# Kernel tuning notes

Hardware: AMD Instinct MI355X
Metric: run time of the kernel (lower is better)

The kernel has to match this reference:

```python
"""Hybrid conditioned decoder trunk: DEPTH layers, each
  macaron half-step SwiGLU FFN -> parallel hybrid token mixer -> macaron half-step SwiGLU FFN,
every sub-layer pre-RMSNorm + adaLN (shift, scale, gate) from a per-sequence vector c.
The hybrid mixer runs, on the same normalised input, (A) causal dilated sliding-window
attention (LongNet mixture of dilations, QK-norm, NoPE) and (B) a gated DeltaNet with short
causal convolutions, from ONE combined input projection; each branch is projected to
D_MODEL, merged by per-channel sigmoid gates, then ONE output projection.
Inputs: x (BATCH, SEQ, D_MODEL), c (BATCH, D_MODEL), per-layer parameters stacked on a
leading DEPTH axis. Output: (BATCH, SEQ, D_MODEL).
"""
import jax, jax.numpy as jnp
from jax import lax
import numpy as np

D_MODEL = 1024
BATCH = 8
SEQ = 2048
DEPTH = 4

ATT_HEAD_DIM = 64
ATT_HEADS_PER_GROUP = D_MODEL // 256
DILATED_GROUPS = ((128, 1), (512, 4), (2048, 16))
N_GROUPS = len(DILATED_GROUPS)
ATT_WIDTH = N_GROUPS * ATT_HEADS_PER_GROUP * ATT_HEAD_DIM
ATT_OUT_WIDTH = ATT_HEADS_PER_GROUP * ATT_HEAD_DIM
ATT_BLOCK = 128

DN_HEAD_DIM = 128
DN_HEADS = D_MODEL // DN_HEAD_DIM
DN_WIDTH = DN_HEADS * DN_HEAD_DIM
CONV_WIDTH = 4
DN_CHUNK = 64

D_FF = 2816
EPS = 1e-6
N_ADA = 9

OFF_DN_QKV = 3 * ATT_WIDTH
OFF_DN_GATE = OFF_DN_QKV + 3 * DN_WIDTH
OFF_DN_A = OFF_DN_GATE + DN_WIDTH
OFF_DN_B = OFF_DN_A + DN_HEADS
OFF_MERGE = OFF_DN_B + DN_HEADS
N_IN = OFF_MERGE + 2 * D_MODEL


def rms_norm(x, g):
    xf = x.astype(jnp.float32)
    y = xf * lax.rsqrt(jnp.mean(xf * xf, axis=-1, keepdims=True) + EPS)
    return (y * g.astype(jnp.float32)).astype(x.dtype)


def l2_norm(x):
    xf = x.astype(jnp.float32)
    return xf * lax.rsqrt(jnp.sum(xf * xf, axis=-1, keepdims=True) + EPS)


def modulate(h, shift, scale):
    return h * (1.0 + scale[:, None, :]) + shift[:, None, :]


def swiglu(h, w_up, w_down):
    gate, up = jnp.split(h @ w_up, 2, axis=-1)
    return (jax.nn.silu(gate) * up) @ w_down


def dilated_group_attention(q, k, v, window, dilation):
    """Causal strided window: query t reads t, t-d, ..., t-window.
    q, k, v: (B, T, H, hd). Returns o (B, T, H, hd) f32 and log-sum-exp (B, T, H) f32."""
    B, T, H, hd = q.shape
    L = T // dilation
    w_sub = window // dilation
    Lp = -(-L // ATT_BLOCK) * ATT_BLOCK
    nb = Lp // ATT_BLOCK

    def to_blocks(t):
        t = t.reshape(B, L, dilation, H, hd).transpose(0, 2, 1, 3, 4)
        t = jnp.pad(t, ((0, 0), (0, 0), (0, Lp - L), (0, 0), (0, 0)))
        return t.reshape(B, dilation, nb, ATT_BLOCK, H, hd)

    qb, kb, vb = to_blocks(q), to_blocks(k), to_blocks(v)

    def with_prev(t):
        prev = jnp.pad(t, ((0, 0), (0, 0), (1, 0), (0, 0), (0, 0), (0, 0)))[:, :, :-1]
        return jnp.concatenate([prev, t], axis=3)

    kk, vv = with_prev(kb), with_prev(vb)
    s = jnp.einsum('bgnqhd,bgnkhd->bgnhqk', qb, kk,
                   preferred_element_type=jnp.float32) * (ATT_HEAD_DIM ** -0.5)
    qi = jnp.arange(ATT_BLOCK)[:, None]
    kj = jnp.arange(2 * ATT_BLOCK)[None, :]
    dist = ATT_BLOCK + qi - kj
    blk = jnp.arange(nb)[:, None, None]
    valid = (dist >= 0) & (dist <= w_sub) & ((blk > 0) | (kj >= ATT_BLOCK))
    s = jnp.where(valid[None, None, :, None], s, -jnp.inf)
    m = jnp.max(s, axis=-1, keepdims=True)
    p = jnp.exp(s - m)
    denom = jnp.sum(p, axis=-1, keepdims=True)
    o = jnp.einsum('bgnhqk,bgnkhd->bgnqhd', p / denom, vv.astype(jnp.float32))
    lse = (m + jnp.log(denom))[..., 0].transpose(0, 1, 2, 4, 3)
    o = o.reshape(B, dilation, Lp, H, hd)[:, :, :L].transpose(0, 2, 1, 3, 4).reshape(B, T, H, hd)
    lse = lse.reshape(B, dilation, Lp, H)[:, :, :L].transpose(0, 2, 1, 3).reshape(B, T, H)
    return o, lse


def causal_depthwise_conv(x, w):
    """x: (B, T, C), w: (CONV_WIDTH, C); tap CONV_WIDTH-1 multiplies the current token."""
    T = x.shape[1]
    xp = jnp.pad(x, ((0, 0), (CONV_WIDTH - 1, 0), (0, 0)))
    return sum(xp[:, i:i + T] * w[i] for i in range(CONV_WIDTH))


def chunk_gated_delta_rule(q, k, v, g, beta):
    """S_t = a_t (I - b_t k_t k_t^T) S_{t-1} + b_t k_t v_t^T, o_t = S_t^T q_t, a_t = exp(g_t).
    q, k: (B, T, H, dk), v: (B, T, H, dv), g, beta: (B, T, H); all f32. Returns (B, T, H, dv)."""
    B, T, H, dk = q.shape
    dv = v.shape[-1]
    C = DN_CHUNK
    N = T // C

    def chunks(t):
        t = t.reshape(B, N, C, H, *t.shape[3:])
        return jnp.moveaxis(t, 3, 2)

    q, k, v, g, beta = chunks(q), chunks(k), chunks(v), chunks(g), chunks(beta)
    gc = jnp.cumsum(g, axis=-1)
    tril = jnp.tril(jnp.ones((C, C), dtype=bool))
    strict = tril & ~jnp.eye(C, dtype=bool)
    diff = gc[..., :, None] - gc[..., None, :]
    ldec = jnp.where(tril, jnp.exp(jnp.where(tril, diff, 0.0)), 0.0)
    kb = k * beta[..., None]
    vb = v * beta[..., None]
    a_mat = jnp.where(strict, jnp.einsum('bnhid,bnhjd->bnhij', kb, k) * ldec, 0.0)
    eye = jnp.broadcast_to(jnp.eye(C, dtype=jnp.float32), a_mat.shape)
    t_inv = lax.linalg.triangular_solve(eye + a_mat, eye, left_side=True, lower=True)
    u = jnp.einsum('bnhij,bnhjd->bnhid', t_inv, vb)
    w = jnp.einsum('bnhij,bnhjd->bnhid', t_inv, kb * jnp.exp(gc)[..., None])
    attn_intra = jnp.where(tril, jnp.einsum('bnhid,bnhjd->bnhij', q, k) * ldec, 0.0)
    q_dec = q * jnp.exp(gc)[..., None]
    k_dec = k * jnp.exp(gc[..., -1:] - gc)[..., None]
    g_last = jnp.exp(gc[..., -1])

    def step(S, inp):
        w_c, u_c, qd_c, kd_c, a_c, gl_c = inp
        v_new = u_c - jnp.einsum('bhcd,bhde->bhce', w_c, S)
        o = jnp.einsum('bhcd,bhde->bhce', qd_c, S) + jnp.einsum('bhij,bhje->bhie', a_c, v_new)
        S = S * gl_c[..., None, None] + jnp.einsum('bhcd,bhce->bhde', kd_c, v_new)
        return S, o

    xs = tuple(jnp.moveaxis(t, 1, 0) for t in (w, u, q_dec, k_dec, attn_intra, g_last))
    S0 = jnp.zeros((B, H, dk, dv), jnp.float32)
    _, o = lax.scan(step, S0, xs)
    return o.transpose(1, 0, 3, 2, 4).reshape(B, T, H, dv)


def hybrid_mixer(h, w_in, q_norm, k_norm, conv_w, a_log, dt_bias, dn_norm,
                 w_proj_att, w_proj_dn, w_out):
    B, T, _ = h.shape
    z = h @ w_in
    qkv = z[..., :OFF_DN_QKV].reshape(B, T, 3, N_GROUPS, ATT_HEADS_PER_GROUP, ATT_HEAD_DIM)
    q = rms_norm(qkv[:, :, 0], q_norm)
    k = rms_norm(qkv[:, :, 1], k_norm)
    v = qkv[:, :, 2]
    outs, lses = [], []
    for gi, (window, dilation) in enumerate(DILATED_GROUPS):
        o, lse = dilated_group_attention(q[:, :, gi], k[:, :, gi], v[:, :, gi], window, dilation)
        outs.append(o)
        lses.append(lse)
    wts = jax.nn.softmax(jnp.stack(lses), axis=0)
    y_att = jnp.sum(wts[..., None] * jnp.stack(outs), axis=0)
    y_att = y_att.reshape(B, T, ATT_OUT_WIDTH).astype(h.dtype) @ w_proj_att
    dn_qkv = jax.nn.silu(causal_depthwise_conv(z[..., OFF_DN_QKV:OFF_DN_GATE], conv_w))
    dq, dk, dv = jnp.split(dn_qkv, 3, axis=-1)
    dq = l2_norm(dq.reshape(B, T, DN_HEADS, DN_HEAD_DIM)) * (DN_HEAD_DIM ** -0.5)
    dk = l2_norm(dk.reshape(B, T, DN_HEADS, DN_HEAD_DIM))
    dv = dv.reshape(B, T, DN_HEADS, DN_HEAD_DIM).astype(jnp.float32)
    a_in = z[..., OFF_DN_A:OFF_DN_B].astype(jnp.float32)
    b_in = z[..., OFF_DN_B:OFF_MERGE].astype(jnp.float32)
    g_log = -jnp.exp(a_log.astype(jnp.float32)) * jax.nn.softplus(a_in + dt_bias.astype(jnp.float32))
    beta = jax.nn.sigmoid(b_in)
    o_dn = chunk_gated_delta_rule(dq, dk, dv, g_log, beta)
    out_gate = z[..., OFF_DN_GATE:OFF_DN_A].reshape(B, T, DN_HEADS, DN_HEAD_DIM).astype(jnp.float32)
    o_dn = rms_norm(o_dn, dn_norm) * jax.nn.silu(out_gate)
    y_dn = o_dn.reshape(B, T, DN_WIDTH).astype(h.dtype) @ w_proj_dn
    g_att, g_dn = jnp.split(jax.nn.sigmoid(z[..., OFF_MERGE:]), 2, axis=-1)
    return (g_att * y_att + g_dn * y_dn) @ w_out


def setup_inputs(seed: int = 0) -> dict:
    key = jax.random.key(seed)
    ks = iter(jax.random.split(key, 32))

    def nrm(shape, scale):
        return jax.random.normal(next(ks), shape, jnp.float32) * scale

    def gain(shape):
        return 1.0 + nrm(shape, 0.05)

    L, D = DEPTH, D_MODEL
    x = nrm((BATCH, SEQ, D), 1.0)
    c = nrm((BATCH, D), 1.0)
    ada_w = nrm((L, D, N_ADA * D), 0.02)
    ada_b = nrm((L, N_ADA * D), 0.1)
    norm_ff1 = gain((L, D))
    ffn1_w_up = nrm((L, D, 2 * D_FF), D ** -0.5)
    ffn1_w_down = nrm((L, D_FF, D), D_FF ** -0.5)
    norm_mix = gain((L, D))
    w_in = nrm((L, D, N_IN), D ** -0.5)
    q_norm = gain((L, ATT_HEAD_DIM))
    k_norm = gain((L, ATT_HEAD_DIM))
    conv_w = nrm((L, CONV_WIDTH, 3 * DN_WIDTH), CONV_WIDTH ** -0.5)
    a_log = jnp.log(jax.random.uniform(next(ks), (L, DN_HEADS), jnp.float32, 1.0, 16.0))
    dt = jnp.exp(jax.random.uniform(next(ks), (L, DN_HEADS), jnp.float32,
                                    float(np.log(1e-3)), float(np.log(1e-1))))
    dt_bias = jnp.log(jnp.expm1(dt))
    dn_norm = gain((L, DN_HEAD_DIM))
    w_proj_att = nrm((L, ATT_OUT_WIDTH, D), ATT_OUT_WIDTH ** -0.5)
    w_proj_dn = nrm((L, DN_WIDTH, D), DN_WIDTH ** -0.5)
    w_out = nrm((L, D, D), D ** -0.5)
    norm_ff2 = gain((L, D))
    ffn2_w_up = nrm((L, D, 2 * D_FF), D ** -0.5)
    ffn2_w_down = nrm((L, D_FF, D), D_FF ** -0.5)
    return {"x": x, "c": c, "ada_w": ada_w, "ada_b": ada_b,
            "norm_ff1": norm_ff1, "ffn1_w_up": ffn1_w_up, "ffn1_w_down": ffn1_w_down,
            "norm_mix": norm_mix, "w_in": w_in, "q_norm": q_norm, "k_norm": k_norm,
            "conv_w": conv_w, "a_log": a_log, "dt_bias": dt_bias, "dn_norm": dn_norm,
            "w_proj_att": w_proj_att, "w_proj_dn": w_proj_dn, "w_out": w_out,
            "norm_ff2": norm_ff2, "ffn2_w_up": ffn2_w_up, "ffn2_w_down": ffn2_w_down}


def reference(x, c, ada_w, ada_b, norm_ff1, ffn1_w_up, ffn1_w_down, norm_mix, w_in,
              q_norm, k_norm, conv_w, a_log, dt_bias, dn_norm, w_proj_att, w_proj_dn,
              w_out, norm_ff2, ffn2_w_up, ffn2_w_down):
    c_act = jax.nn.silu(c)
    for l in range(DEPTH):
        mod = c_act @ ada_w[l] + ada_b[l]
        (sh1, sc1, gt1, sh2, sc2, gt2, sh3, sc3, gt3) = jnp.split(mod, N_ADA, axis=-1)
        h = modulate(rms_norm(x, norm_ff1[l]), sh1, sc1)
        x = x + 0.5 * gt1[:, None, :] * swiglu(h, ffn1_w_up[l], ffn1_w_down[l])
        h = modulate(rms_norm(x, norm_mix[l]), sh2, sc2)
        x = x + gt2[:, None, :] * hybrid_mixer(h, w_in[l], q_norm[l], k_norm[l], conv_w[l],
                                                a_log[l], dt_bias[l], dn_norm[l],
                                                w_proj_att[l], w_proj_dn[l], w_out[l])
        h = modulate(rms_norm(x, norm_ff2[l]), sh3, sc3)
        x = x + 0.5 * gt3[:, None, :] * swiglu(h, ffn2_w_up[l], ffn2_w_down[l])
    return x
```

## Files before the change

kernel.hip:

```cpp
#include <hip/hip_runtime.h>
#include <hip/hip_cooperative_groups.h>
#include <cstdio>
#include <cstdint>
namespace cg = cooperative_groups;

typedef unsigned short bf16_t;
typedef short bf16x8 __attribute__((ext_vector_type(8)));
typedef short s16x4 __attribute__((ext_vector_type(4)));
typedef float f32x4 __attribute__((ext_vector_type(4)));
typedef float f32x16 __attribute__((ext_vector_type(16)));
typedef unsigned u32x4 __attribute__((ext_vector_type(4)));
typedef unsigned u32x2 __attribute__((ext_vector_type(2)));

#define DI __device__ __forceinline__
#define MFMA16(a, b, c) __builtin_amdgcn_mfma_f32_16x16x32_bf16((a), (b), (c), 0, 0, 0)
#define MFMA32(a, b, c) __builtin_amdgcn_mfma_f32_32x32x16_bf16((a), (b), (c), 0, 0, 0)

constexpr int DM = 1024, NB = 8, SEQ = 2048, MTOK = NB * SEQ, DFF = 2816, DEPTH = 4;
constexpr int ZLD = 3072;
constexpr int NINP = 8704;
constexpr int Z_DNGATE = 0, Z_MERGE = 1024;
constexpr int LDS_BYTES = 147456;
constexpr int VLDS = 73728;
constexpr int LROW = 144;
// ... 160 lines not shown
  STG_B(1, 0, 1); STG_A(1, 0, 1); STG_B(1, 1, 1);
  WAIT_V(6); BAR;
#pragma unroll 1
  for (int t = 0; t < nt - 2; t += 2) {
    LDB(B0, 0, 0); SCHED; LDA(0, 0); STG_A(1, 1, t + 1);
    WAIT_L(8); BAR; WAIT_L(0); MMA(0, 0, B0); BAR; SCHED;
    LDB(B1, 0, 1); STG_B(0, 0, t + 2);
    BAR; WAIT_L(0); MMA(0, 1, B1); BAR;
    LDA(0, 1); STG_A(0, 0, t + 2);
    BAR; WAIT_L(0); MMA(1, 0, B0); BAR; SCHED;
    STG_B(0, 1, t + 2);
    WAIT_V(6); BAR; MMA(1, 1, B1); BAR;
    LDB(B0, 1, 0); SCHED; LDA(1, 0); STG_A(0, 1, t + 2);
    WAIT_L(8); BAR; WAIT_L(0); MMA(0, 0, B0); BAR; SCHED;
    LDB(B1, 1, 1); STG_B(1, 0, t + 3);
    BAR; WAIT_L(0); MMA(0, 1, B1); BAR;
    LDA(1, 1); STG_A(1, 0, t + 3);
    BAR; WAIT_L(0); MMA(1, 0, B0); BAR; SCHED;
    STG_B(1, 1, t + 3);
    WAIT_V(6); BAR; MMA(1, 1, B1); BAR;
  }
  { LDB(B0, 0, 0); LDA(0, 0); STG_A(1, 1, nt - 1);
    BAR; WAIT_L(0); MMA(0, 0, B0); BAR;
    LDB(B1, 0, 1); BAR; WAIT_L(0); MMA(0, 1, B1); BAR;
    LDA(0, 1); WAIT_V(4); BAR; WAIT_L(0); MMA(1, 0, B0); MMA(1, 1, B1); BAR; }
  { LDB(B0, 1, 0); LDA(1, 0); WAIT_V(2); BAR; WAIT_L(0); MMA(0, 0, B0); BAR;
    LDB(B1, 1, 1); WAIT_V(0); BAR; WAIT_L(0); MMA(0, 1, B1); BAR;
    LDA(1, 1); BAR; WAIT_L(0); MMA(1, 0, B0); MMA(1, 1, B1); BAR; }
  if (wr == 0) BAR;
#undef STG_A
#undef STG_B
#undef LDA
#undef LDB
#undef MMA
#undef WAIT_V
#undef WAIT_L
#undef BAR
#undef SCHED
}

DI void tile_decode(int t, int& mt, int& nt) {
  const int xcd = t & 7, local = t >> 3;
  mt = 8 * xcd + (local & 7); nt = local >> 3;
}
template <int MH> DI void zero_acc(f32x4 (&acc)[MH][4]) {
#pragma unroll
  for (int m = 0; m < MH; ++m)
#pragma unroll
    for (int n = 0; n < 4; ++n) acc[m][n] = (f32x4){0.f, 0.f, 0.f, 0.f};
}
#define GEMM_IDS const int tid = real_tid(), lane = tid & 63, wid = tid >> 6, wr = wid >> 2, wc = wid & 3, fr = lane & 15, fq = lane >> 4
#define GEMM_IDS_AGAIN const int tid = real_tid(), lane = tid & 63, wid = tid >> 6, wr = wid >> 2, wc = wid & 3, fr = lane & 15, fq = lane >> 4; (void)lane; (void)wr; (void)wc
#define EROW(m) ((size_t)mt * 256 + ((m) >> 2) * 128 + wr * 64 + ((m) & 3) * 16 + fr)
#define ECOL(n) (nt * 256 + wc * 32 + ((n) & 1) * 16 + ((n) >> 1) * 128 + fq * 4)

template <int MH> DI void up_epilogue(const Params& p, const f32x4 (&acc)[MH][4], int mt, int half, int nt, int wr, int wc, int fr, int fq) {
#pragma unroll
  for (int m = 0; m < MH; ++m) {
    const size_t row = (size_t)mt * 256 + (MH == 8 ? (m >> 2) : half) * 128 + wr * 64 + (m & 3) * 16 + fr;
#pragma unroll
    for (int n = 0; n < 2; ++n) {
      const int hc = nt * 128 + wc * 32 + n * 16 + fq * 4;
      float o[4];
#pragma unroll
      for (int j = 0; j < 4; ++j) { const float g = acc[m][n][j], u = acc[m][n + 2][j]; o[j] = siluf_(g) * u; }
      u32x2 w; w[0] = pk2(o[0], o[1]); w[1] = pk2(o[2], o[3]);
      *(u32x2*)(WSB(p, hidden) + row * DFF + hc) = w;
    }
  }
}
DI void tail_decode(int bid, int nfull, int& mt, int& nt, int& half) { tile_decode(nfull + ((bid >> 4) << 3) + (bid & 7), mt, nt); half = (bid >> 3) & 1; }

DI void gemm_up_phase(const Params& p, const bf16_t* Bt, char* lds) {
  GEMM_IDS; (void)lane;
  constexpr int NT = 22, NFULL = (64 * NT / 256) * 256;
  for (int t = real_bid(); t < 64 * NT; t += gridDim.x) {
    int mt, nt; tile_decode(t, mt, nt);
    f32x4 acc[8][4]; zero_acc(acc);
    gemm_core(WSB(p, h) + (size_t)mt * 256 * DM, DM, Bt + (size_t)nt * 256 * DM, DM, DM, acc, lds);
    GEMM_IDS_AGAIN;
    up_epilogue<8>(p, acc, mt, 0, nt, wr, wc, fr, fq);
  }
}

DI void gemm_res_phase(const Params& p, const bf16_t* A, int K, const bf16_t* Bt, const float* gate, float coef, char* lds) {
  GEMM_IDS; (void)lane;
  constexpr int NT = 4;
  for (int t = real_bid(); t < 64 * NT; t += gridDim.x) {
    int mt, nt; tile_decode(t, mt, nt);
    f32x4 acc[8][4]; zero_acc(acc);
    gemm_core(A + (size_t)mt * 256 * K, K, Bt + (size_t)nt * 256 * K, K, K, acc, lds);
    GEMM_IDS_AGAIN;
    const int b = mt >> 3;
#pragma unroll
    for (int n = 0; n < 4; ++n) {
      const int col = ECOL(n);
      const f32x4 gv = *(const f32x4*)(gate + (size_t)b * 9216 + col);
#pragma unroll
      for (int m = 0; m < 8; ++m) {
        float* xp = p.out + EROW(m) * DM + col;
        f32x4 xv = *(const f32x4*)xp;
        xv = xv + (gv * acc[m][n]) * coef;
        *(f32x4*)xp = xv;
        if (m & 1) __builtin_amdgcn_sched_barrier(0);
      }
    }
  }
}

template <int MH> DI void in_epilogue(const Params& p, const f32x4 (&acc)[MH][4], int mt, int half, int nt, int wr, int wc, int fr, int fq) {
  if (nt < 9) {
#pragma unroll
    for (int n = 0; n < 4; ++n) {
      const int col = ECOL(n), sq = col / 768, rem = col - sq * 768, g = rem >> 8, hh = (rem >> 6) & 3, dd = rem & 63;
      const int sh = (g == 0) ? 0 : (g == 1 ? 2 : 4);
#pragma unroll
      for (int m = 0; m < MH; ++m) {
        const size_t row = (size_t)mt * 256 + (MH == 8 ? (m >> 2) : half) * 128 + wr * 64 + (m & 3) * 16 + fr;
        const int b = (int)(row >> 11), t = (int)(row & 2047);
        const int ridx = ((t & ((1 << sh) - 1)) << (11 - sh)) + (t >> sh);
        u32x2 w; w[0] = pk2(acc[m][n][0], acc[m][n][1]); w[1] = pk2(acc[m][n][2], acc[m][n][3]);
        *(u32x2*)(WSB(p, zatt) + ((size_t)((((b * 3 + sq) * 3 + g) * 4 + hh) * 2048 + ridx)) * 64 + dd) = w;
      }
    }
  } else if (nt < 21) {
#pragma unroll
    for (int n = 0; n < 4; ++n) {
      const int c = ECOL(n) - 2304, seg = c >> 10, hd = (c >> 7) & 7, cc = c & 127;
#pragma unroll
      for (int m = 0; m < MH; ++m) {
        const size_t row = (size_t)mt * 256 + (MH == 8 ? (m >> 2) : half) * 128 + wr * 64 + (m & 3) * 16 + fr;
        const int b = (int)(row >> 11), t = (int)(row & 2047);
        u32x2 w; w[0] = pk2(acc[m][n][0], acc[m][n][1]); w[1] = pk2(acc[m][n][2], acc[m][n][3]);
        *(u32x2*)(WSB(p, zdn) + ((size_t)(((b * 8 + hd) * 3 + seg) * 2048 + t)) * 128 + cc) = w;
      }
    }
  } else if (nt < 33) {
#pragma unroll
    for (int m = 0; m < MH; ++m) {
      const size_t row = (size_t)mt * 256 + (MH == 8 ? (m >> 2) : half) * 128 + wr * 64 + (m & 3) * 16 + fr;
#pragma unroll
      for (int n = 0; n < 4; ++n) {
        u32x2 w; w[0] = pk2(acc[m][n][0], acc[m][n][1]); w[1] = pk2(acc[m][n][2], acc[m][n][3]);
        *(u32x2*)(WSB(p, z) + row * ZLD + (ECOL(n) - 5376)) = w;
      }
    }
  } else if (wc == 0) {
#pragma unroll
    for (int m = 0; m < MH; ++m) *(f32x4*)(WSF(p, ab) + ((size_t)mt * 256 + (MH == 8 ? (m >> 2) : half) * 128 + wr * 64 + (m & 3) * 16 + fr) * 16 + fq * 4) = acc[m][0];
  }
}
DI void gemm_in_phase(const Params& p, const bf16_t* Win, char* lds) {
  GEMM_IDS; (void)lane;
  constexpr int NT = 34, NFULL = (64 * NT / 256) * 256;
  for (int t = real_bid(); t < 64 * NT; t += gridDim.x) {
    int mt, nt; tile_decode(t, mt, nt);
    f32x4 acc[8][4]; zero_acc(acc);
    gemm_core(WSB(p, h) + (size_t)mt * 256 * DM, DM, Win + (size_t)nt * 256 * DM, DM, DM, acc, lds);
    GEMM_IDS_AGAIN;
    in_epilogue<8>(p, acc, mt, 0, nt, wr, wc, fr, fq);
  }
}

DI void gemm_proj_phase(const Params& p, const bf16_t* Wpa, const bf16_t* Wpd, char* lds) {
  GEMM_IDS; (void)lane;
  constexpr int NT = 4;
  for (int t = real_bid(); t < 64 * NT; t += gridDim.x) {
    int mt, nt; tile_decode(t, mt, nt);
    f32x4 acc[8][4]; zero_acc(acc);
    gemm_core(WSB(p, yatt) + (size_t)mt * 256 * 256, 256, Wpa + (size_t)nt * 256 * 256, 256, 256, acc, lds);
    GEMM_IDS_AGAIN;
#pragma unroll
    for (int m = 0; m < 8; ++m) {
      const size_t row = EROW(m);
#pragma unroll
      for (int n = 0; n < 4; ++n) {
        const int col = ECOL(n);
        const u32x2 gz = *(const u32x2*)(WSB(p, z) + row * ZLD + Z_MERGE + col);
        const float o0 = sigmoidf_(bflo(gz[0])) * acc[m][n][0], o1 = sigmoidf_(bfhi(gz[0])) * acc[m][n][1];
        const float o2 = sigmoidf_(bflo(gz[1])) * acc[m][n][2], o3 = sigmoidf_(bfhi(gz[1])) * acc[m][n][3];
        u32x2 w; w[0] = pk2(o0, o1); w[1] = pk2(o2, o3);
        *(u32x2*)(WSB(p, mrg) + row * DM + col) = w;
      }
      __builtin_amdgcn_sched_barrier(0);
    }
  }
  for (int t = real_bid(); t < 64 * NT; t += gridDim.x) {
    int mt, nt; tile_decode(t, mt, nt);
    f32x4 acc[8][4]; zero_acc(acc);
    gemm_core(WSB(p, odn) + (size_t)mt * 256 * DM, DM, Wpd + (size_t)nt * 256 * DM, DM, DM, acc, lds);
    GEMM_IDS_AGAIN;
#pragma unroll
    for (int m = 0; m < 8; ++m) {
      const size_t row = EROW(m);
#pragma unroll
      for (int n = 0; n < 4; ++n) {
        const int col = ECOL(n);
        const u32x2 gz = *(const u32x2*)(WSB(p, z) + row * ZLD + Z_MERGE + DM + col);
        const u32x2 pv = *(const u32x2*)(WSB(p, mrg) + row * DM + col);
        const float o0 = bflo(pv[0]) + sigmoidf_(bflo(gz[0])) * acc[m][n][0], o1 = bfhi(pv[0]) + sigmoidf_(bfhi(gz[0])) * acc[m][n][1];
        const float o2 = bflo(pv[1]) + sigmoidf_(bflo(gz[1])) * acc[m][n][2], o3 = bfhi(pv[1]) + sigmoidf_(bfhi(gz[1])) * acc[m][n][3];
        u32x2 w; w[0] = pk2(o0, o1); w[1] = pk2(o2, o3);
        *(u32x2*)(WSB(p, mrg) + row * DM + col) = w;
      }
      __builtin_amdgcn_sched_barrier(0);
    }
  }
}

DI void convert_matrix(const float* __restrict__ src, int ldsrc, bf16_t* __restrict__ dst, int K, int ncoltiles, int kind, char* lds, int start, int stride) {
  float* tl = (float*)lds;
  const int tid = opaque_tid();
  const int nkt = K >> 6;
  const int nitems = ncoltiles * nkt;
  for (int it = start; it < nitems; it += stride) {
    const int ct = it / nkt, kt = it - ct * nkt;
    int srccol0 = ct * 64, nvalid = 64;
    if (kind == 1) { const int T = ct >> 2, q = ct & 3; srccol0 = (q >> 1) * DFF + T * 128 + (q & 1) * 64; }
    else if (kind == 2) {
      if (ct < 100) srccol0 = ct * 64;
      else if (ct < 132) srccol0 = 6416 + (ct - 100) * 64;
      else if (ct == 132) { srccol0 = 6400; nvalid = 16; }
      else { srccol0 = 0; nvalid = 0; }
    }
    const int r = tid >> 4, c4 = (tid & 15) * 4;
#pragma unroll
    for (int ps = 0; ps < 4; ++ps) {
      const int kk = r + 16 * ps;
      f32x4 v = (f32x4){0.f, 0.f, 0.f, 0.f};
      if (c4 < nvalid) v = *(const f32x4*)(src + (size_t)(kt * 64 + kk) * ldsrc + srccol0 + c4);
      tl[kk * 65 + c4 + 0] = v[0]; tl[kk * 65 + c4 + 1] = v[1]; tl[kk * 65 + c4 + 2] = v[2]; tl[kk * 65 + c4 + 3] = v[3];
    }
    __syncthreads();
#pragma unroll
    for (int ps = 0; ps < 2; ++ps) {
      const int n = (tid >> 3) + 32 * ps, k8 = (tid & 7) * 8;
      float v[8];
#pragma unroll
      for (int e = 0; e < 8; ++e) v[e] = tl[(k8 + e) * 65 + n];
      *(u32x4*)(dst + (size_t)(ct * 64 + n) * K + kt * 64 + k8) = pack8(v);
    }
    __syncthreads();
  }
}

DI void convert_layer(const Params& p, int l, char* lds, int start, int stride) {
  convert_matrix(p.w_up1 + (size_t)l * DM * 2 * DFF, 2 * DFF, WSW(p, W_up1, l), DM, 88, 1, lds, start, stride);
  convert_matrix(p.w_down1 + (size_t)l * DFF * DM, DM, WSW(p, W_down1, l), DFF, 16, 0, lds, start, stride);
  convert_matrix(p.w_in + (size_t)l * DM * 8464, 8464, WSW(p, W_in, l), DM, 136, 2, lds, start, stride);
  convert_matrix(p.w_pa + (size_t)l * 256 * DM, DM, WSW(p, W_pa, l), 256, 16, 0, lds, start, stride);
  convert_matrix(p.w_pd + (size_t)l * DM * DM, DM, WSW(p, W_pd, l), DM, 16, 0, lds, start, stride);
  convert_matrix(p.w_out + (size_t)l * DM * DM, DM, WSW(p, W_out, l), DM, 16, 0, lds, start, stride);
  convert_matrix(p.w_up2 + (size_t)l * DM * 2 * DFF, 2 * DFF, WSW(p, W_up2, l), DM, 88, 1, lds, start, stride);
  convert_matrix(p.w_down2 + (size_t)l * DFF * DM, DM, WSW(p, W_down2, l), DFF, 16, 0, lds, start, stride);
}

DI void norm_phase(const Params& p, const float* g, const float* shift, const float* scale  ) {
  const int tid = opaque_tid(), lane = tid & 63, wid = tid >> 6;
  const int nw = VGRID * 4;
  for (int row = opaque_bid() * 4 + wid; row < MTOK; row += nw) {
    const int b = row >> 11;
    const float* xp = p.out + (size_t)row * DM;
    f32x4 v[4]; float ss = 0.f;
#pragma unroll
    for (int i = 0; i < 4; ++i) { v[i] = *(const f32x4*)(xp + i * 256 + lane * 4); ss += v[i][0] * v[i][0] + v[i][1] * v[i][1] + v[i][2] * v[i][2] + v[i][3] * v[i][3]; }
#pragma unroll
    for (int o = 1; o < 64; o <<= 1) ss += shx(ss, o, lane);
    const float rstd = rsqrtf(ss * (1.f / DM) + EPS);
#pragma unroll
    for (int i = 0; i < 4; ++i) {
      const int col = i * 256 + lane * 4;
      const f32x4 gv = *(const f32x4*)(g + col), sc = *(const f32x4*)(scale + (size_t)b * 9216 + col), sh = *(const f32x4*)(shift + (size_t)b * 9216 + col);
      float o[4];
#pragma unroll
      for (int j = 0; j < 4; ++j) o[j] = v[i][j] * rstd * gv[j] * (1.f + sc[j]) + sh[j];
      u32x2 w; w[0] = pk2(o[0], o[1]); w[1] = pk2(o[2], o[3]);
      *(u32x2*)(WSB(p, h) + (size_t)row * DM + col) = w;
    }
  }
}

DI void phase0(const Params& p, char* lds) {
  float* cact = (float*)lds;
  float* red = (float*)(lds + 32768);
  const int tid = opaque_tid(), lane = tid & 63, wid = tid >> 6;
  for (int it = opaque_bid(); it < 144; it += VGRID) {
    const int l = it / 36, cb = it - l * 36;
    for (int i = tid; i < NB * DM; i += 256) cact[i] = siluf_(p.c[i]);
    __syncthreads();
    float acc[8][4];
#pragma unroll
    for (int b = 0; b < 8; ++b)
#pragma unroll
      for (int e = 0; e < 4; ++e) acc[b][e] = 0.f;
    const float* wp = p.ada_w + (size_t)l * DM * 9216 + cb * 256 + lane * 4;
    const int kbeg = wid * 256;
    for (int k = kbeg; k < kbeg + 256; k += 4) {
      const f32x4 w0 = *(const f32x4*)(wp + (size_t)(k + 0) * 9216), w1 = *(const f32x4*)(wp + (size_t)(k + 1) * 9216);
      const f32x4 w2 = *(const f32x4*)(wp + (size_t)(k + 2) * 9216), w3 = *(const f32x4*)(wp + (size_t)(k + 3) * 9216);
#pragma unroll
      for (int b = 0; b < 8; ++b) {
        const f32x4 cv = *(const f32x4*)(cact + b * DM + k);
#pragma unroll
        for (int e = 0; e < 4; ++e) acc[b][e] += cv[0] * w0[e] + cv[1] * w1[e] + cv[2] * w2[e] + cv[3] * w3[e];
      }
    }
#pragma unroll
    for (int b = 0; b < 8; ++b)
#pragma unroll
      for (int e = 0; e < 4; ++e) red[(wid * 8 + b) * 256 + lane * 4 + e] = acc[b][e];
    __syncthreads();
#pragma unroll
    for (int b = 0; b < 8; ++b) {
      const float s = red[(0 * 8 + b) * 256 + tid] + red[(1 * 8 + b) * 256 + tid] + red[(2 * 8 + b) * 256 + tid] + red[(3 * 8 + b) * 256 + tid];
      WSF(p, mod)[((size_t)l * 8 + b) * 9216 + cb * 256 + tid] = s + p.ada_b[(size_t)l * 9216 + cb * 256 + tid];
    }
    __syncthreads();
  }
  const size_t n4 = (size_t)MTOK * DM / 4;
  for (size_t i = (size_t)opaque_bid() * 256 + tid; i < n4; i += (size_t)VGRID * 256) ((f32x4*)p.out)[i] = ((const f32x4*)p.x)[i];
}

DI void attn_item(const Params& p, int l, int item, char* lds) {
  const int tid = opaque_tid(), lane = tid & 63, w = tid >> 6, r = lane & 31, hf = lane >> 5;
  const int blk16 = item & 15, hh = (item >> 4) & 3, rest = item >> 6, g = rest % 3, b = rest / 3;
  const int d = (g == 0) ? 1 : (g == 1 ? 4 : 16);
  const int nbk = 16 / d, res = blk16 / nbk, nb = blk16 - res * nbk;
  const int qcol = g * 256 + hh * 64;
  const int Lsub = 2048 / d;
  const bf16_t* zq = WSB(p, zatt) + ((size_t)((((b * 3 + 0) * 3 + g) * 4 + hh) * 2048 + res * Lsub)) * 64;
  const bf16_t* zk = WSB(p, zatt) + ((size_t)((((b * 3 + 1) * 3 + g) * 4 + hh) * 2048 + res * Lsub)) * 64;
  const bf16_t* zv = WSB(p, zatt) + ((size_t)((((b * 3 + 2) * 3 + g) * 4 + hh) * 2048 + res * Lsub)) * 64;
  bf16_t* VT = (bf16_t*)lds;
  float* nrm = (float*)(lds + 64 * 528);
  if (tid < 128) nrm[tid] = (tid < 64) ? p.q_norm[l * 64 + tid] : p.k_norm[l * 64 + tid - 64];
  const int qi = 32 * w + r;
  const int tq = (128 * nb + qi) * d + res;
  u32x4 vraw[8], qraw[4], kraw[5][4];
  {
    const int lk = 128 * (nb - 1) + tid, lkc = lk < 0 ? 0 : lk;
    const u32x4* src = (const u32x4*)(zv + (size_t)lkc * 64);
#pragma unroll
    for (int i = 0; i < 8; ++i) vraw[i] = src[i];
    const bf16_t* qp = zq + (size_t)(128 * nb + qi) * 64 + 8 * hf;
#pragma unroll
    for (int s = 0; s < 4; ++s) qraw[s] = *(const u32x4*)(qp + 16 * s);
#pragma unroll
    for (int i = 0; i < 2; ++i) {
      const int lkk = 128 * (nb - 1) + 32 * (w + i) + r, lkkc = lkk < 0 ? 0 : lkk;
      const bf16_t* kp = zk + (size_t)lkkc * 64 + 8 * hf;
#pragma unroll
      for (int s = 0; s < 4; ++s) kraw[i][s] = *(const u32x4*)(kp + 16 * s);
    }
  }
  __builtin_amdgcn_sched_barrier(0);
  {
    const int key = tid;
#pragma unroll
    for (int i = 0; i < 8; ++i)
#pragma unroll
      for (int e = 0; e < 4; ++e) {
        VT[(8 * i + 2 * e) * 264 + key] = (bf16_t)(vraw[i][e] & 0xffffu);
        VT[(8 * i + 2 * e + 1) * 264 + key] = (bf16_t)(vraw[i][e] >> 16);
      }
  }
  __syncthreads();
  bf16x8 qf[4];
  {
    float qv[4][8]; float ss = 0.f;
#pragma unroll
    for (int s = 0; s < 4; ++s) {
      unpack8(qraw[s], qv[s]);
#pragma unroll
// ... 441 lines not shown
  nloc = mine > 0u ? mine : 1u; nx = cnt > 0u ? cnt : 1u;
}
DI void xcd_barrier_impl(const XcdBarrier& b) {
  asm volatile("s_waitcnt vmcnt(0)" ::: "memory");
  __syncthreads();
  if (threadIdx.x == 0) {
    unsigned* bar = b.bar; asm volatile("" : "+s"(bar));
    __builtin_amdgcn_s_waitcnt(0);
    const unsigned nloc = b.st[0], nx = b.st[1];
    const unsigned old = xb_add(&bar[XB_XSUB(b.x)], 1u);
    const unsigned gen = old / nloc;
    if (old + 1u == (gen + 1u) * nloc) {
      __builtin_amdgcn_fence(__ATOMIC_RELEASE, "agent");
      asm volatile("s_waitcnt vmcnt(0)" ::: "memory");
      const unsigned og = xb_add(&bar[XB_TOP], 1u);
      const unsigned tg = og / nx;
      if (og + 1u == (tg + 1u) * nx) xb_add(&bar[XB_TOPGEN], 1u);
      else XB_SPIN(xb_ld(&bar[XB_TOPGEN]) == tg, bar);
      __builtin_amdgcn_fence(__ATOMIC_ACQUIRE, "agent");
      xb_add(&bar[XB_XGEN(b.x)], 1u);
      asm volatile("s_waitcnt vmcnt(0)" ::: "memory");
    } else {
      XB_SPIN(xb_ld(&bar[XB_XGEN(b.x)]) == gen, bar);
      __builtin_amdgcn_fence(__ATOMIC_ACQUIRE, "agent");
      asm volatile("s_waitcnt vmcnt(0)" ::: "memory");
    }
  }
  __syncthreads();
}

DI void xcd_barrier_census(char* ws, char* lds) {
  if (threadIdx.x == 0) {
    unsigned nloc, nx; xcd_barrier_complete((unsigned*)(ws + O_bar), xb_xcc_id(), nloc, nx);
    volatile LAS unsigned* st = (volatile LAS unsigned*)(lds + LDS_BYTES); st[0] = nloc; st[1] = nx;
  }
  __syncthreads();
}
DI void xcd_barrier_ws(char* ws, char* lds) {
  XcdBarrier b; b.bar = (unsigned*)(ws + O_bar); b.x = xb_xcc_id(); b.st = (volatile LAS unsigned*)(lds + LDS_BYTES);
  xcd_barrier_impl(b);
}
__global__ void __launch_bounds__(512, 2) fwd_megakernel(Params p) {
  __shared__ __attribute__((aligned(16))) char lds[LDS_BYTES + 16];
  cg::grid_group grid = cg::this_grid();
  if (threadIdx.x == 0) { *(volatile LAS unsigned*)(lds + LDS_BYTES) = 0u; *(volatile LAS unsigned*)(lds + LDS_BYTES + 4) = 0u; }
  __syncthreads();
  (void)xcd_barrier_post((unsigned*)(p.ws + O_bar), (volatile LAS unsigned*)(lds + LDS_BYTES));
  phase0(p, vlds(lds));
  convert_layer(p, 0, vlds(lds), opaque_bid(), VGRID);
  grid.sync();
  xcd_barrier_census(p.ws, lds);
  for (int l = 0; l < DEPTH; ++l) {
    const float* modl = WSF(p, mod) + (size_t)l * 8 * 9216;
    norm_phase(p, p.norm_ff1 + l * DM, modl + 0 * DM, modl + 1 * DM);
    xcd_barrier_ws(p.ws, lds);
    gemm_up_phase(p, WSW(p, W_up1, l), lds);
    xcd_barrier_ws(p.ws, lds);
    gemm_res_phase(p, WSB(p, hidden), DFF, WSW(p, W_down1, l), modl + 2 * DM, 0.5f, lds);
    xcd_barrier_ws(p.ws, lds);
    norm_phase(p, p.norm_mix + l * DM, modl + 3 * DM, modl + 4 * DM);
    xcd_barrier_ws(p.ws, lds);
    gemm_in_phase(p, WSW(p, W_in, l), lds);
    xcd_barrier_ws(p.ws, lds);
    {
      char* vl = vlds(lds);
      for (int it = opaque_bid(); it < 2048 + 512; it += VGRID) {
        if (it < 2048) dn_f1_item(p, l, it, vl); else attn_item(p, l, it - 2048, vl);
      }
    }
    xcd_barrier_ws(p.ws, lds);
    {
      char* vl = vlds(lds);
      const int vb = opaque_bid();
      if (vb < 256) dn_f2_item(p, vb, vl);
      else {
        for (int it = 512 + vb - 256; it < 1536; it += VGRID - 256) attn_item(p, l, it, vl);
        if (l + 1 < DEPTH) convert_layer(p, l + 1, vl, vb - 256, VGRID - 256);
      }
    }
    xcd_barrier_ws(p.ws, lds);
    elem_phase(p, l);
    xcd_barrier_ws(p.ws, lds);
    gemm_proj_phase(p, WSW(p, W_pa, l), WSW(p, W_pd, l), lds);
    xcd_barrier_ws(p.ws, lds);
    gemm_res_phase(p, WSB(p, mrg), DM, WSW(p, W_out, l), modl + 5 * DM, 1.0f, lds);
    xcd_barrier_ws(p.ws, lds);
    norm_phase(p, p.norm_ff2 + l * DM, modl + 6 * DM, modl + 7 * DM);
    xcd_barrier_ws(p.ws, lds);
    gemm_up_phase(p, WSW(p, W_up2, l), lds);
    xcd_barrier_ws(p.ws, lds);
    gemm_res_phase(p, WSB(p, hidden), DFF, WSW(p, W_down2, l), modl + 8 * DM, 0.5f, lds);
    xcd_barrier_ws(p.ws, lds);
  }
}

extern "C" void kernel_launch(void* const* d_in, const int* in_sizes, int n_in, void* d_out, int out_size, void* d_ws, size_t ws_size, hipStream_t stream) {
  static int grid_blocks = 0;
  if (!grid_blocks) {
    int dev = 0, cus = 0, per_cu = 0;
    hipGetDevice(&dev);
    hipDeviceGetAttribute(&cus, hipDeviceAttributeMultiprocessorCount, dev);
    hipOccupancyMaxActiveBlocksPerMultiprocessor(&per_cu, fwd_megakernel, 512, 0);
    if (per_cu > 1) per_cu = 1;
    grid_blocks = cus * per_cu;
    if (grid_blocks % 8) grid_blocks -= grid_blocks % 8;
  }
  Params p{};
  const float* const* in = (const float* const*)d_in;
  p.x = in[0]; p.c = in[1]; p.ada_w = in[2]; p.ada_b = in[3]; p.norm_ff1 = in[4]; p.w_up1 = in[5]; p.w_down1 = in[6]; p.norm_mix = in[7];
  p.w_in = in[8]; p.q_norm = in[9]; p.k_norm = in[10]; p.conv_w = in[11]; p.a_log = in[12]; p.dt_bias = in[13]; p.dn_norm = in[14];
  p.w_pa = in[15]; p.w_pd = in[16]; p.w_out = in[17]; p.norm_ff2 = in[18]; p.w_up2 = in[19]; p.w_down2 = in[20];
  p.out = (float*)d_out;
  p.ws = (char*)d_ws;
  if (WS_TOTAL > ws_size) { fprintf(stderr, "kernel_launch: workspace too small (%zu needed, %zu given)\n", (size_t)WS_TOTAL, ws_size); return; }
  if (hipMemsetAsync(p.ws + O_bar, 0, (size_t)3456 * 4, stream) != hipSuccess) fprintf(stderr, "kernel_launch: barrier memset failed\n");
  void* args[] = {&p};
  hipError_t e = hipLaunchCooperativeKernel((void*)fwd_megakernel, dim3(grid_blocks), dim3(512), args, 0, stream);
  if (e != hipSuccess) fprintf(stderr, "cooperative launch failed: %s (grid %d)\n", hipGetErrorString(e), grid_blocks);
}
```

Baseline: 6.237 ms.

## Widen GEMM epilogue stores, drop x copy, rework adaLN modulation GEMV

The weight-conversion transpose now permutes output columns so each lane's MFMA accumulator fragments cover 8 contiguous columns, and all GEMM epilogues use 16-byte loads and stores instead of 8-byte ones. The initial copy of x into the output buffer is removed: layer 0 reads x directly in its first norm and residual phases. The adaLN GEMV is restructured into smaller column blocks with scalar weight loads over more items, and the silu(c) computation is hoisted out of the item loop. These changes target fewer, wider memory transactions and less startup work, but they depend on the column permutation matching the MFMA fragment layout exactly.

After: 5.966 ms. -4.4%, faster.

```diff
diff --git a/kernel.hip b/kernel.hip
--- a/kernel.hip
+++ b/kernel.hip
@@ -236,21 +236,19 @@
 #define GEMM_IDS const int tid = real_tid(), lane = tid & 63, wid = tid >> 6, wr = wid >> 2, wc = wid & 3, fr = lane & 15, fq = lane >> 4
 #define GEMM_IDS_AGAIN const int tid = real_tid(), lane = tid & 63, wid = tid >> 6, wr = wid >> 2, wc = wid & 3, fr = lane & 15, fq = lane >> 4; (void)lane; (void)wr; (void)wc
 #define EROW(m) ((size_t)mt * 256 + ((m) >> 2) * 128 + wr * 64 + ((m) & 3) * 16 + fr)
-#define ECOL(n) (nt * 256 + wc * 32 + ((n) & 1) * 16 + ((n) >> 1) * 128 + fq * 4)
+#define ECOL8(bj) (nt * 256 + (bj) * 128 + wc * 32 + fq * 8)
 
 template <int MH> DI void up_epilogue(const Params& p, const f32x4 (&acc)[MH][4], int mt, int half, int nt, int wr, int wc, int fr, int fq) {
 #pragma unroll
   for (int m = 0; m < MH; ++m) {
     const size_t row = (size_t)mt * 256 + (MH == 8 ? (m >> 2) : half) * 128 + wr * 64 + (m & 3) * 16 + fr;
-#pragma unroll
-    for (int n = 0; n < 2; ++n) {
-      const int hc = nt * 128 + wc * 32 + n * 16 + fq * 4;
-      float o[4];
-#pragma unroll
-      for (int j = 0; j < 4; ++j) { const float g = acc[m][n][j], u = acc[m][n + 2][j]; o[j] = siluf_(g) * u; }
-      u32x2 w; w[0] = pk2(o[0], o[1]); w[1] = pk2(o[2], o[3]);
-      *(u32x2*)(WSB(p, hidden) + row * DFF + hc) = w;
-    }
+    const int hc = nt * 128 + wc * 32 + fq * 8;
+    float o[8];
+#pragma unroll
+    for (int n = 0; n < 2; ++n)
+#pragma unroll
+      for (int j = 0; j < 4; ++j) { const float g = acc[m][n][j], u = acc[m][n + 2][j]; o[4 * n + j] = siluf_(g) * u; }
+    *(u32x4*)(WSB(p, hidden) + row * DFF + hc) = pack8(o);
   }
 }
 DI void tail_decode(int bid, int nfull, int& mt, int& nt, int& half) { tile_decode(nfull + ((bid >> 4) << 3) + (bid & 7), mt, nt); half = (bid >> 3) & 1; }
@@ -267,7 +265,7 @@
   }
 }
 
-DI void gemm_res_phase(const Params& p, const bf16_t* A, int K, const bf16_t* Bt, const float* gate, float coef, char* lds) {
+DI void gemm_res_phase(const Params& p, const float* xin, const bf16_t* A, int K, const bf16_t* Bt, const float* gate, float coef, char* lds) {
   GEMM_IDS; (void)lane;
   constexpr int NT = 4;
   for (int t = real_bid(); t < 64 * NT; t += gridDim.x) {
@@ -277,15 +275,15 @@
     GEMM_IDS_AGAIN;
     const int b = mt >> 3;
 #pragma unroll
-    for (int n = 0; n < 4; ++n) {
-      const int col = ECOL(n);
-      const f32x4 gv = *(const f32x4*)(gate + (size_t)b * 9216 + col);
+    for (int bj = 0; bj < 2; ++bj) {
+      const int col = ECOL8(bj);
+      const f32x4 g0 = *(const f32x4*)(gate + (size_t)b * 9216 + col), g1 = *(const f32x4*)(gate + (size_t)b * 9216 + col + 4);
 #pragma unroll
       for (int m = 0; m < 8; ++m) {
-        float* xp = p.out + EROW(m) * DM + col;
-        f32x4 xv = *(const f32x4*)xp;
-        xv = xv + (gv * acc[m][n]) * coef;
-        *(f32x4*)xp = xv;
+        const size_t xo = EROW(m) * DM + col;
+        f32x4 x0 = *(const f32x4*)(xin + xo), x1 = *(const f32x4*)(xin + xo + 4);
+        x0 = x0 + (g0 * acc[m][2 * bj]) * coef; x1 = x1 + (g1 * acc[m][2 * bj + 1]) * coef;
+        *(f32x4*)(p.out + xo) = x0; *(f32x4*)(p.out + xo + 4) = x1;
         if (m & 1) __builtin_amdgcn_sched_barrier(0);
       }
     }
@@ -293,46 +291,48 @@
 }
 
 template <int MH> DI void in_epilogue(const Params& p, const f32x4 (&acc)[MH][4], int mt, int half, int nt, int wr, int wc, int fr, int fq) {
+#define IN_ROW(m) ((size_t)mt * 256 + (MH == 8 ? ((m) >> 2) : half) * 128 + wr * 64 + ((m) & 3) * 16 + fr)
+#define IN_PK(m, bj) ((u32x4){pk2(acc[m][2 * (bj)][0], acc[m][2 * (bj)][1]), pk2(acc[m][2 * (bj)][2], acc[m][2 * (bj)][3]), pk2(acc[m][2 * (bj) + 1][0], acc[m][2 * (bj) + 1][1]), pk2(acc[m][2 * (bj) + 1][2], acc[m][2 * (bj) + 1][3])})
   if (nt < 9) {
 #pragma unroll
-    for (int n = 0; n < 4; ++n) {
-      const int col = ECOL(n), sq = col / 768, rem = col - sq * 768, g = rem >> 8, hh = (rem >> 6) & 3, dd = rem & 63;
+    for (int bj = 0; bj < 2; ++bj) {
+      const int col = ECOL8(bj), sq = col / 768, rem = col - sq * 768, g = rem >> 8, hh = (rem >> 6) & 3, dd = rem & 63;
       const int sh = (g == 0) ? 0 : (g == 1 ? 2 : 4);
 #pragma unroll
       for (int m = 0; m < MH; ++m) {
-        const size_t row = (size_t)mt * 256 + (MH == 8 ? (m >> 2) : half) * 128 + wr * 64 + (m & 3) * 16 + fr;
+        const size_t row = IN_ROW(m);
         const int b = (int)(row >> 11), t = (int)(row & 2047);
         const int ridx = ((t & ((1 << sh) - 1)) << (11 - sh)) + (t >> sh);
-        u32x2 w; w[0] = pk2(acc[m][n][0], acc[m][n][1]); w[1] = pk2(acc[m][n][2], acc[m][n][3]);
-        *(u32x2*)(WSB(p, zatt) + ((size_t)((((b * 3 + sq) * 3 + g) * 4 + hh) * 2048 + ridx)) * 64 + dd) = w;
+        *(u32x4*)(WSB(p, zatt) + ((size_t)((((b * 3 + sq) * 3 + g) * 4 + hh) * 2048 + ridx)) * 64 + dd) = IN_PK(m, bj);
       }
     }
   } else if (nt < 21) {
 #pragma unroll
-    for (int n = 0; n < 4; ++n) {
-      const int c = ECOL(n) - 2304, seg = c >> 10, hd = (c >> 7) & 7, cc = c & 127;
+    for (int bj = 0; bj < 2; ++bj) {
+      const int c = ECOL8(bj) - 2304, seg = c >> 10, hd = (c >> 7) & 7, cc = c & 127;
 #pragma unroll
       for (int m = 0; m < MH; ++m) {
-        const size_t row = (size_t)mt * 256 + (MH == 8 ? (m >> 2) : half) * 128 + wr * 64 + (m & 3) * 16 + fr;
+        const size_t row = IN_ROW(m);
         const int b = (int)(row >> 11), t = (int)(row & 2047);
-        u32x2 w; w[0] = pk2(acc[m][n][0], acc[m][n][1]); w[1] = pk2(acc[m][n][2], acc[m][n][3]);
-        *(u32x2*)(WSB(p, zdn) + ((size_t)(((b * 8 + hd) * 3 + seg) * 2048 + t)) * 128 + cc) = w;
+        *(u32x4*)(WSB(p, zdn) + ((size_t)(((b * 8 + hd) * 3 + seg) * 2048 + t)) * 128 + cc) = IN_PK(m, bj);
       }
     }
   } else if (nt < 33) {
 #pragma unroll
     for (int m = 0; m < MH; ++m) {
-      const size_t row = (size_t)mt * 256 + (MH == 8 ? (m >> 2) : half) * 128 + wr * 64 + (m & 3) * 16 + fr;
-#pragma unroll
-      for (int n = 0; n < 4; ++n) {
-        u32x2 w; w[0] = pk2(acc[m][n][0], acc[m][n][1]); w[1] = pk2(acc[m][n][2], acc[m][n][3]);
-        *(u32x2*)(WSB(p, z) + row * ZLD + (ECOL(n) - 5376)) = w;
-      }
-    }
-  } else if (wc == 0) {
-#pragma unroll
-    for (int m = 0; m < MH; ++m) *(f32x4*)(WSF(p, ab) + ((size_t)mt * 256 + (MH == 8 ? (m >> 2) : half) * 128 + wr * 64 + (m & 3) * 16 + fr) * 16 + fq * 4) = acc[m][0];
-  }
+      const size_t row = IN_ROW(m);
+#pragma unroll
+      for (int bj = 0; bj < 2; ++bj) *(u32x4*)(WSB(p, z) + row * ZLD + (ECOL8(bj) - 5376)) = IN_PK(m, bj);
+    }
+  } else if (wc == 0 && fq < 2) {
+#pragma unroll
+    for (int m = 0; m < MH; ++m) {
+      float* ap = WSF(p, ab) + IN_ROW(m) * 16 + fq * 8;
+      *(f32x4*)ap = acc[m][0]; *(f32x4*)(ap + 4) = acc[m][1];
+    }
+  }
+#undef IN_ROW
+#undef IN_PK
 }
 DI void gemm_in_phase(const Params& p, const bf16_t* Win, char* lds) {
   GEMM_IDS; (void)lane;
@@ -358,13 +358,13 @@
     for (int m = 0; m < 8; ++m) {
       const size_t row = EROW(m);
 #pragma unroll
-      for (int n = 0; n < 4; ++n) {
-        const int col = ECOL(n);
-        const u32x2 gz = *(const u32x2*)(WSB(p, z) + row * ZLD + Z_MERGE + col);
-        const float o0 = sigmoidf_(bflo(gz[0])) * acc[m][n][0], o1 = sigmoidf_(bfhi(gz[0])) * acc[m][n][1];
-        const float o2 = sigmoidf_(bflo(gz[1])) * acc[m][n][2], o3 = sigmoidf_(bfhi(gz[1])) * acc[m][n][3];
-        u32x2 w; w[0] = pk2(o0, o1); w[1] = pk2(o2, o3);
-        *(u32x2*)(WSB(p, mrg) + row * DM + col) = w;
+      for (int bj = 0; bj < 2; ++bj) {
+        const int col = ECOL8(bj);
+        const u32x4 gz = *(const u32x4*)(WSB(p, z) + row * ZLD + Z_MERGE + col);
+        float gt[8], o[8]; unpack8(gz, gt);
+#pragma unroll
+        for (int e = 0; e < 8; ++e) o[e] = sigmoidf_(gt[e]) * acc[m][2 * bj + (e >> 2)][e & 3];
+        *(u32x4*)(WSB(p, mrg) + row * DM + col) = pack8(o);
       }
       __builtin_amdgcn_sched_barrier(0);
     }
@@ -378,14 +378,14 @@
     for (int m = 0; m < 8; ++m) {
       const size_t row = EROW(m);
 #pragma unroll
-      for (int n = 0; n < 4; ++n) {
-        const int col = ECOL(n);
-        const u32x2 gz = *(const u32x2*)(WSB(p, z) + row * ZLD + Z_MERGE + DM + col);
-        const u32x2 pv = *(const u32x2*)(WSB(p, mrg) + row * DM + col);
-        const float o0 = bflo(pv[0]) + sigmoidf_(bflo(gz[0])) * acc[m][n][0], o1 = bfhi(pv[0]) + sigmoidf_(bfhi(gz[0])) * acc[m][n][1];
-        const float o2 = bflo(pv[1]) + sigmoidf_(bflo(gz[1])) * acc[m][n][2], o3 = bfhi(pv[1]) + sigmoidf_(bfhi(gz[1])) * acc[m][n][3];
-        u32x2 w; w[0] = pk2(o0, o1); w[1] = pk2(o2, o3);
-        *(u32x2*)(WSB(p, mrg) + row * DM + col) = w;
+      for (int bj = 0; bj < 2; ++bj) {
+        const int col = ECOL8(bj);
+        const u32x4 gz = *(const u32x4*)(WSB(p, z) + row * ZLD + Z_MERGE + DM + col);
+        const u32x4 pv = *(const u32x4*)(WSB(p, mrg) + row * DM + col);
+        float gt[8], pr[8], o[8]; unpack8(gz, gt); unpack8(pv, pr);
+#pragma unroll
+        for (int e = 0; e < 8; ++e) o[e] = pr[e] + sigmoidf_(gt[e]) * acc[m][2 * bj + (e >> 2)][e & 3];
+        *(u32x4*)(WSB(p, mrg) + row * DM + col) = pack8(o);
       }
       __builtin_amdgcn_sched_barrier(0);
     }
@@ -420,8 +420,9 @@
     for (int ps = 0; ps < 2; ++ps) {
       const int n = (tid >> 3) + 32 * ps, k8 = (tid & 7) * 8;
       float v[8];
-#pragma unroll
-      for (int e = 0; e < 8; ++e) v[e] = tl[(k8 + e) * 65 + n];
+      const int nl = (n & 32) + 8 * ((n & 15) >> 2) + 4 * ((n >> 4) & 1) + (n & 3);
+#pragma unroll
+      for (int e = 0; e < 8; ++e) v[e] = tl[(k8 + e) * 65 + nl];
       *(u32x4*)(dst + (size_t)(ct * 64 + n) * K + kt * 64 + k8) = pack8(v);
     }
     __syncthreads();
@@ -439,12 +440,12 @@
   convert_matrix(p.w_down2 + (size_t)l * DFF * DM, DM, WSW(p, W_down2, l), DFF, 16, 0, lds, start, stride);
 }
 
-DI void norm_phase(const Params& p, const float* g, const float* shift, const float* scale  ) {
+DI void norm_phase(const Params& p, const float* xin, const float* g, const float* shift, const float* scale  ) {
   const int tid = opaque_tid(), lane = tid & 63, wid = tid >> 6;
   const int nw = VGRID * 4;
   for (int row = opaque_bid() * 4 + wid; row < MTOK; row += nw) {
     const int b = row >> 11;
-    const float* xp = p.out + (size_t)row * DM;
+    const float* xp = xin + (size_t)row * DM;
     f32x4 v[4]; float ss = 0.f;
 #pragma unroll
     for (int i = 0; i < 4; ++i) { v[i] = *(const f32x4*)(xp + i * 256 + lane * 4); ss += v[i][0] * v[i][0] + v[i][1] * v[i][1] + v[i][2] * v[i][2] + v[i][3] * v[i][3]; }
@@ -468,41 +469,37 @@
   float* cact = (float*)lds;
   float* red = (float*)(lds + 32768);
   const int tid = opaque_tid(), lane = tid & 63, wid = tid >> 6;
-  for (int it = opaque_bid(); it < 144; it += VGRID) {
-    const int l = it / 36, cb = it - l * 36;
-    for (int i = tid; i < NB * DM; i += 256) cact[i] = siluf_(p.c[i]);
+  for (int i = tid; i < NB * DM; i += 256) cact[i] = siluf_(p.c[i]);
+  __syncthreads();
+  for (int it = opaque_bid(); it < 576; it += VGRID) {
+    const int l = it / 144, cb = it - l * 144;
+    float acc[8];
+#pragma unroll
+    for (int b = 0; b < 8; ++b) acc[b] = 0.f;
+    const float* wp = p.ada_w + (size_t)l * DM * 9216 + cb * 64 + lane;
+    const int kbeg = wid * 256;
+#pragma unroll 1
+    for (int k = kbeg; k < kbeg + 256; k += 8) {
+      float wv[8];
+#pragma unroll
+      for (int u = 0; u < 8; ++u) wv[u] = wp[(size_t)(k + u) * 9216];
+#pragma unroll
+      for (int b = 0; b < 8; ++b) {
+        const f32x4 c0 = *(const f32x4*)(cact + b * DM + k), c1 = *(const f32x4*)(cact + b * DM + k + 4);
+        acc[b] += c0[0] * wv[0] + c0[1] * wv[1] + c0[2] * wv[2] + c0[3] * wv[3] + c1[0] * wv[4] + c1[1] * wv[5] + c1[2] * wv[6] + c1[3] * wv[7];
+      }
+    }
+#pragma unroll
+    for (int b = 0; b < 8; ++b) red[(wid * 8 + b) * 64 + lane] = acc[b];
     __syncthreads();
-    float acc[8][4];
-#pragma unroll
-    for (int b = 0; b < 8; ++b)
-#pragma unroll
-      for (int e = 0; e < 4; ++e) acc[b][e] = 0.f;
-    const float* wp = p.ada_w + (size_t)l * DM * 9216 + cb * 256 + lane * 4;
-    const int kbeg = wid * 256;
-    for (int k = kbeg; k < kbeg + 256; k += 4) {
-      const f32x4 w0 = *(const f32x4*)(wp + (size_t)(k + 0) * 9216), w1 = *(const f32x4*)(wp + (size_t)(k + 1) * 9216);
-      const f32x4 w2 = *(const f32x4*)(wp + (size_t)(k + 2) * 9216), w3 = *(const f32x4*)(wp + (size_t)(k + 3) * 9216);
-#pragma unroll
-      for (int b = 0; b < 8; ++b) {
-        const f32x4 cv = *(const f32x4*)(cact + b * DM + k);
-#pragma unroll
-        for (int e = 0; e < 4; ++e) acc[b][e] += cv[0] * w0[e] + cv[1] * w1[e] + cv[2] * w2[e] + cv[3] * w3[e];
-      }
-    }
-#pragma unroll
-    for (int b = 0; b < 8; ++b)
-#pragma unroll
-      for (int e = 0; e < 4; ++e) red[(wid * 8 + b) * 256 + lane * 4 + e] = acc[b][e];
+#pragma unroll
+    for (int h2 = 0; h2 < 2; ++h2) {
+      const int b = (tid >> 6) + 4 * h2, c = tid & 63;
+      const float sum = red[(0 * 8 + b) * 64 + c] + red[(1 * 8 + b) * 64 + c] + red[(2 * 8 + b) * 64 + c] + red[(3 * 8 + b) * 64 + c];
+      WSF(p, mod)[((size_t)l * 8 + b) * 9216 + cb * 64 + c] = sum + p.ada_b[(size_t)l * 9216 + cb * 64 + c];
+    }
     __syncthreads();
-#pragma unroll
-    for (int b = 0; b < 8; ++b) {
-      const float s = red[(0 * 8 + b) * 256 + tid] + red[(1 * 8 + b) * 256 + tid] + red[(2 * 8 + b) * 256 + tid] + red[(3 * 8 + b) * 256 + tid];
-      WSF(p, mod)[((size_t)l * 8 + b) * 9216 + cb * 256 + tid] = s + p.ada_b[(size_t)l * 9216 + cb * 256 + tid];
-    }
-    __syncthreads();
-  }
-  const size_t n4 = (size_t)MTOK * DM / 4;
-  for (size_t i = (size_t)opaque_bid() * 256 + tid; i < n4; i += (size_t)VGRID * 256) ((f32x4*)p.out)[i] = ((const f32x4*)p.x)[i];
+  }
 }
 
 DI void attn_item(const Params& p, int l, int item, char* lds) {
@@ -1050,13 +1047,13 @@
   xcd_barrier_census(p.ws, lds);
   for (int l = 0; l < DEPTH; ++l) {
     const float* modl = WSF(p, mod) + (size_t)l * 8 * 9216;
-    norm_phase(p, p.norm_ff1 + l * DM, modl + 0 * DM, modl + 1 * DM);
+    norm_phase(p, l == 0 ? p.x : p.out, p.norm_ff1 + l * DM, modl + 0 * DM, modl + 1 * DM);
     xcd_barrier_ws(p.ws, lds);
     gemm_up_phase(p, WSW(p, W_up1, l), lds);
     xcd_barrier_ws(p.ws, lds);
-    gemm_res_phase(p, WSB(p, hidden), DFF, WSW(p, W_down1, l), modl + 2 * DM, 0.5f, lds);
-    xcd_barrier_ws(p.ws, lds);
-    norm_phase(p, p.norm_mix + l * DM, modl + 3 * DM, modl + 4 * DM);
+    gemm_res_phase(p, l == 0 ? p.x : p.out, WSB(p, hidden), DFF, WSW(p, W_down1, l), modl + 2 * DM, 0.5f, lds);
+    xcd_barrier_ws(p.ws, lds);
+    norm_phase(p, p.out, p.norm_mix + l * DM, modl + 3 * DM, modl + 4 * DM);
     xcd_barrier_ws(p.ws, lds);
     gemm_in_phase(p, WSW(p, W_in, l), lds);
     xcd_barrier_ws(p.ws, lds);
@@ -1081,13 +1078,13 @@
     xcd_barrier_ws(p.ws, lds);
     gemm_proj_phase(p, WSW(p, W_pa, l), WSW(p, W_pd, l), lds);
     xcd_barrier_ws(p.ws, lds);
-    gemm_res_phase(p, WSB(p, mrg), DM, WSW(p, W_out, l), modl + 5 * DM, 1.0f, lds);
-    xcd_barrier_ws(p.ws, lds);
-    norm_phase(p, p.norm_ff2 + l * DM, modl + 6 * DM, modl + 7 * DM);
+    gemm_res_phase(p, p.out, WSB(p, mrg), DM, WSW(p, W_out, l), modl + 5 * DM, 1.0f, lds);
+    xcd_barrier_ws(p.ws, lds);
+    norm_phase(p, p.out, p.norm_ff2 + l * DM, modl + 6 * DM, modl + 7 * DM);
     xcd_barrier_ws(p.ws, lds);
     gemm_up_phase(p, WSW(p, W_up2, l), lds);
     xcd_barrier_ws(p.ws, lds);
-    gemm_res_phase(p, WSB(p, hidden), DFF, WSW(p, W_down2, l), modl + 8 * DM, 0.5f, lds);
+    gemm_res_phase(p, p.out, WSB(p, hidden), DFF, WSW(p, W_down2, l), modl + 8 * DM, 0.5f, lds);
     xcd_barrier_ws(p.ws, lds);
   }
 }
```
